# Kernel tuning notes

Measured on AMD Instinct MI355X. Metric: run time of the kernel, lower is better.

The kernel has to match this reference:

```python
"""Hybrid streaming-encoder trunk: DEPTH post-norm (DeepNorm) layers, each with
(1) a parallel-branch token mixer (stick-breaking attention branch + S5 diagonal
state-space branch, Griffin-style per-channel sigmoid-gated merge, one output
projection) and (2) a dense SwiGLU channel mixer; every sub-layer is modulated
by a per-sequence conditioning vector through adaLN shift / scale / gate.

Inputs:  x (BATCH, SEQ, D_MODEL) float32, c (BATCH, D_MODEL) float32, plus the
         per-layer parameters stacked along a leading DEPTH axis.
Output:  (BATCH, SEQ, D_MODEL).
"""
import math
import jax, jax.numpy as jnp
from jax import lax

D_MODEL = 1024
BATCH = 4
SEQ = 8192
DEPTH = 2

CHUNK = 64
Q_BLOCK = 128
SB_HEADS = 8
SB_HEAD_DIM = 64
SB_WIDTH = SB_HEADS * SB_HEAD_DIM
SSM_WIDTH = D_MODEL // 2
SSM_GROUP = 16
SSM_GROUPS = SSM_WIDTH // SSM_GROUP
SSM_STATE = 64
DT_MIN = 1e-3
DT_MAX = 1e-1
FFN_HIDDEN = ((8 * D_MODEL // 3 + 255) // 256) * 256
IN_SPLITS = (SB_WIDTH, 2 * SB_WIDTH, 3 * SB_WIDTH, 3 * SB_WIDTH + SSM_WIDTH,
             3 * SB_WIDTH + SSM_WIDTH + D_MODEL)
IN_COLS = 3 * SB_WIDTH + SSM_WIDTH + 2 * D_MODEL
N_MOD = 6
DEEPNORM_ALPHA = (2 * DEPTH) ** 0.25
DEEPNORM_BETA = (8 * DEPTH) ** -0.25
LN_EPS = 1e-5


def _normalize(x):
    """Parameter-free LayerNorm, statistics in float32."""
    xf = x.astype(jnp.float32)
    mu = jnp.mean(xf, axis=-1, keepdims=True)
    var = jnp.mean(jnp.square(xf - mu), axis=-1, keepdims=True)
    return ((xf - mu) * lax.rsqrt(var + LN_EPS)).astype(x.dtype)


def _layer_norm(x, g, b):
    return _normalize(x) * g + b


def stick_breaking_attention(q, k, v):
    """q, k, v: (B, S, H, Dh). Strictly causal stick-breaking attention.
    beta[t,s] = sigmoid(q_t.k_s / sqrt(Dh));
    A[t,s] = beta[t,s] * prod_{s<j<t} (1 - beta[t,j]), in log space.
    Returns (B, S, H*Dh)."""
    b, s, h, dh = q.shape
    nb = s // Q_BLOCK
    f32 = jnp.float32
    qb = q.astype(f32).reshape(b, nb, Q_BLOCK, h, dh).transpose(1, 0, 3, 2, 4)
    kt = k.astype(f32).transpose(0, 2, 1, 3)
    vt = v.astype(f32).transpose(0, 2, 1, 3)
    key_pos = jnp.arange(s, dtype=jnp.int32)
    scale = 1.0 / math.sqrt(dh)

    def one_block(args):
        q_blk, blk = args
        q_pos = blk * Q_BLOCK + jnp.arange(Q_BLOCK, dtype=jnp.int32)
        z = jnp.einsum('bhqd,bhkd->bhqk', q_blk, kt) * scale
        causal = key_pos[None, :] < q_pos[:, None]
        log_beta = jax.nn.log_sigmoid(z)
        log_one_minus = jnp.where(causal, log_beta - z, 0.0)
        after = lax.cumsum(log_one_minus, axis=3, reverse=True) - log_one_minus
        w = jnp.where(causal, jnp.exp(log_beta + after), 0.0)
        return jnp.einsum('bhqk,bhkd->bhqd', w, vt)

    out = lax.map(one_block, (qb, jnp.arange(nb, dtype=jnp.int32)))
    return out.transpose(1, 0, 3, 2, 4).reshape(b, s, h * dh).astype(v.dtype)


def s5_branch(u, a_re, a_im, log_dt, b_re, b_im, c_re, c_im, d_skip, w_glu, b_glu):
    """u: (B, S, SSM_WIDTH). Grouped MIMO diagonal complex SSM (S5), ZOH,
    scanned forward in time chunk by chunk (associative scan inside a chunk,
    carried state across chunks), then y = Re(C h) + D u, GELU, GLU."""
    f32 = jnp.float32
    c64 = jnp.complex64
    bsz, s, _ = u.shape
    n_chunks = s // CHUNK
    uf = u.astype(f32)
    lam = lax.complex(a_re.astype(f32), a_im.astype(f32))
    dt = jnp.exp(log_dt.astype(f32))[:, None]
    lam_dt = lam * dt
    lam_bar = jnp.exp(lam_dt)
    b_mat = lax.complex(b_re.astype(f32), b_im.astype(f32))
    b_bar = ((lam_bar - 1.0) / lam)[..., None] * b_mat
    c_mat = lax.complex(c_re.astype(f32), c_im.astype(f32))
    steps = jnp.arange(1, CHUNK + 1, dtype=f32)
    powers = jnp.exp(lam_dt[None] * steps[:, None, None].astype(c64))
    a_seq = jnp.broadcast_to(lam_bar[None, None], (CHUNK, bsz, SSM_GROUPS, SSM_STATE))

    u_chunks = uf.reshape(bsz, n_chunks, CHUNK, SSM_GROUPS, SSM_GROUP).transpose(1, 2, 0, 3, 4)

    def combine(left, right):
        a_l, b_l = left
        a_r, b_r = right
        return a_r * a_l, a_r * b_l + b_r

    def step(state, u_c):
        bu = jnp.einsum('gpc,lbgc->lbgp', b_bar, u_c.astype(c64))
        _, h_loc = lax.associative_scan(combine, (a_seq, bu), axis=0)
        h = h_loc + powers[:, None] * state[None]
        y = jnp.einsum('gcp,lbgp->lbgc', c_mat, h).real
        return h[-1], y

    state0 = jnp.zeros((bsz, SSM_GROUPS, SSM_STATE), c64)
    _, ys = lax.scan(step, state0, u_chunks)
    y = ys.transpose(2, 0, 1, 3, 4).reshape(bsz, s, SSM_WIDTH)
    y = y + d_skip.astype(f32) * uf
    y = jax.nn.gelu(y)
    y = y * jax.nn.sigmoid(y @ w_glu.astype(f32) + b_glu.astype(f32))
    return y.astype(u.dtype)


def token_mixer(h, w_in, w_sb_up, a_re, a_im, log_dt, b_re, b_im, c_re, c_im,
                d_skip, w_glu, b_glu, w_ssm_up, w_out):
    """Parallel branches on the same modulated input h (B,S,D)."""
    bsz, s, _ = h.shape
    proj = h @ w_in
    q, k, v, u, g_sb, g_ssm = jnp.split(proj, IN_SPLITS, axis=-1)
    shp = (bsz, s, SB_HEADS, SB_HEAD_DIM)
    y_sb = stick_breaking_attention(q.reshape(shp), k.reshape(shp), v.reshape(shp)) @ w_sb_up
    y_ssm = s5_branch(u, a_re, a_im, log_dt, b_re, b_im, c_re, c_im,
                      d_skip, w_glu, b_glu) @ w_ssm_up
    merged = jax.nn.sigmoid(g_sb) * y_sb + jax.nn.sigmoid(g_ssm) * y_ssm
    return merged @ w_out


def swiglu_ffn(h, w_ffn_in, w_ffn_out):
    gate, up = jnp.split(h @ w_ffn_in, 2, axis=-1)
    return (jax.nn.silu(gate) * up) @ w_ffn_out


def setup_inputs(seed: int = 0) -> dict:
    key = jax.random.key(seed)
    ks = jax.random.split(key, 32)
    f32 = jnp.float32

    def nrm(k, shape, scale):
        return jax.random.normal(k, shape, f32) * scale

    G, P, Cg = SSM_GROUPS, SSM_STATE, SSM_GROUP
    n = jnp.arange(P, dtype=f32)
    return {
        "x": nrm(ks[0], (BATCH, SEQ, D_MODEL), 1.0),
        "c": nrm(ks[1], (BATCH, D_MODEL), 1.0),
        "w_ada": nrm(ks[2], (DEPTH, D_MODEL, N_MOD * D_MODEL), 0.5 * D_MODEL ** -0.5),
        "b_ada": nrm(ks[3], (DEPTH, N_MOD * D_MODEL), 0.02),
        "w_in": nrm(ks[4], (DEPTH, D_MODEL, IN_COLS), D_MODEL ** -0.5),
        "w_sb_up": nrm(ks[5], (DEPTH, SB_WIDTH, D_MODEL), SB_WIDTH ** -0.5),
        "ssm_a_re": -0.5 + nrm(ks[6], (DEPTH, G, P), 0.01),
        "ssm_a_im": math.pi * n + nrm(ks[7], (DEPTH, G, P), 0.01),
        "ssm_log_dt": jax.random.uniform(ks[8], (DEPTH, G), f32,
                                         math.log(DT_MIN), math.log(DT_MAX)),
        "ssm_b_re": nrm(ks[9], (DEPTH, G, P, Cg), (2 * Cg) ** -0.5),
        "ssm_b_im": nrm(ks[10], (DEPTH, G, P, Cg), (2 * Cg) ** -0.5),
        "ssm_c_re": nrm(ks[11], (DEPTH, G, Cg, P), P ** -0.5),
        "ssm_c_im": nrm(ks[12], (DEPTH, G, Cg, P), P ** -0.5),
        "ssm_d": 1.0 + nrm(ks[13], (DEPTH, SSM_WIDTH), 0.1),
        "w_glu": nrm(ks[14], (DEPTH, SSM_WIDTH, SSM_WIDTH), SSM_WIDTH ** -0.5),
        "b_glu": nrm(ks[15], (DEPTH, SSM_WIDTH), 0.02),
        "w_ssm_up": nrm(ks[16], (DEPTH, SSM_WIDTH, D_MODEL), SSM_WIDTH ** -0.5),
        "w_out": nrm(ks[17], (DEPTH, D_MODEL, D_MODEL), D_MODEL ** -0.5 * DEEPNORM_BETA),
        "ln1_g": 1.0 + nrm(ks[18], (DEPTH, D_MODEL), 0.02),
        "ln1_b": nrm(ks[19], (DEPTH, D_MODEL), 0.02),
        "w_ffn_in": nrm(ks[20], (DEPTH, D_MODEL, 2 * FFN_HIDDEN), D_MODEL ** -0.5),
        "w_ffn_out": nrm(ks[21], (DEPTH, FFN_HIDDEN, D_MODEL), FFN_HIDDEN ** -0.5 * DEEPNORM_BETA),
        "ln2_g": 1.0 + nrm(ks[22], (DEPTH, D_MODEL), 0.02),
        "ln2_b": nrm(ks[23], (DEPTH, D_MODEL), 0.02),
    }


def reference(x, c, w_ada, b_ada, w_in, w_sb_up, ssm_a_re, ssm_a_im, ssm_log_dt,
              ssm_b_re, ssm_b_im, ssm_c_re, ssm_c_im, ssm_d, w_glu, b_glu,
              w_ssm_up, w_out, ln1_g, ln1_b, w_ffn_in, w_ffn_out, ln2_g, ln2_b):
    c_act = jax.nn.silu(c)
    for l in range(DEPTH):
        mod = c_act @ w_ada[l] + b_ada[l]
        sh_m, sc_m, g_m, sh_f, sc_f, g_f = [m[:, None, :] for m in jnp.split(mod, N_MOD, axis=-1)]
        h = _normalize(x) * (1.0 + sc_m) + sh_m
        y = token_mixer(h, w_in[l], w_sb_up[l], ssm_a_re[l], ssm_a_im[l], ssm_log_dt[l],
                        ssm_b_re[l], ssm_b_im[l], ssm_c_re[l], ssm_c_im[l], ssm_d[l],
                        w_glu[l], b_glu[l], w_ssm_up[l], w_out[l])
        x = _layer_norm(DEEPNORM_ALPHA * x + (1.0 + g_m) * y, ln1_g[l], ln1_b[l])
        h = _normalize(x) * (1.0 + sc_f) + sh_f
        y = swiglu_ffn(h, w_ffn_in[l], w_ffn_out[l])
        x = _layer_norm(DEEPNORM_ALPHA * x + (1.0 + g_f) * y, ln2_g[l], ln2_b[l])
    return x
```

## Files before the change

kernel.hip:

```cpp
#include <hip/hip_runtime.h>
#include <hip/hip_cooperative_groups.h>
#include <cstdio>
#include <cstdint>
namespace cg = cooperative_groups;

#define LAS __attribute__((address_space(3)))
typedef _Float16 f16;
typedef _Float16 f16x8 __attribute__((ext_vector_type(8)));
typedef _Float16 f16x4 __attribute__((ext_vector_type(4)));
typedef float f32x4 __attribute__((ext_vector_type(4)));
typedef float f32x16 __attribute__((ext_vector_type(16)));

constexpr int D = 1024, NB = 4, SEQ = 8192, M = NB * SEQ, NMOD = 6 * D;
constexpr int INC = 4096, FH = 2816;
constexpr float ALPHA = 1.41421356237309515f;
constexpr float LN_EPS = 1e-5f;
constexpr size_t MiB = 1u << 20;
constexpr size_t WS_WL = 29 * MiB;
constexpr size_t W_IN = 0, W_SBUP = 8 * MiB, W_GLU = 9 * MiB, W_SSMUP = 9 * MiB + MiB / 2, W_OUT = 10 * MiB + MiB / 2, W_FIN = 12 * MiB + MiB / 2, W_FOUT = 23 * MiB + MiB / 2;
constexpr size_t WS_SSM = 58 * MiB, WS_SSML = 10 * MiB + MiB / 2;
constexpr size_t S_TW = 0, S_W1 = 6 * MiB, S_KD = 10 * MiB;
constexpr size_t WS_MOD = 79 * MiB;
constexpr size_t MOD_BYTES = 2 * 4 * 6144 * 4;
constexpr size_t WS_BAR = WS_MOD + 256 * 1024, ZERO_BYTES = 256 * 1024 + 16 * 1024;
// ... 62 lines not shown
    Unit cur, nxt; int ui = 0;
    if (!S.next(0, cur)) return;
    f32x4 acc[2][2][4][2];
#pragma unroll
    for (int a = 0; a < 2; ++a)
#pragma unroll
        for (int b = 0; b < 2; ++b)
#pragma unroll
            for (int m = 0; m < 4; ++m)
#pragma unroll
                for (int n = 0; n < 2; ++n) acc[a][b][m][n] = (f32x4){0.f, 0.f, 0.f, 0.f};
    f16x8 At[4][2], B0[2][2], B1[2][2];
    const char* cA = (const char*)g.A + (size_t)cur.pm * tstepA; const char* cB = (const char*)g.Bt + (size_t)cur.pn * tstepB;
    PG8_STAGE(PG8_SB(0, 0), cB, voffB); PG8_STAGE(PG8_SB(0, 1), cB + hstepB, voffB); PG8_STAGE(PG8_SA(0, 0), cA, voffA); PG8_STAGE(PG8_SA(0, 1), cA + hstepA, voffA);
    if (wr == 1) PG8_BAR;
    PG8_WAIT_V(2); PG8_BAR;
    PG8_STAGE(PG8_SB(1, 0), cB + kstep, voffB); PG8_STAGE(PG8_SA(1, 0), cA + kstep, voffA); PG8_STAGE(PG8_SB(1, 1), cB + hstepB + kstep, voffB);
    PG8_WAIT_V(6); PG8_BAR;
    for (;;) {
        const bool has_next = S.next(ui + 1, nxt);
        const char* nA = has_next ? (const char*)g.A + (size_t)nxt.pm * tstepA : cA; const char* nB = has_next ? (const char*)g.Bt + (size_t)nxt.pn * tstepB : cB;
        for (int t = 0; t < nt; t += 2) {
            const bool last = (t == nt - 2);
            const char* a1 = cA + (size_t)(t + 1) * kstep;
            const char* a2 = last ? nA : cA + (size_t)(t + 2) * kstep; const char* b2 = last ? nB : cB + (size_t)(t + 2) * kstep;
            const char* a3 = a2 + kstep; const char* b3 = b2 + kstep;
            PG8_LDB(B0, 0, 0); PG8_LDB(B1, 0, 1); PG8_SCHED; PG8_LDA(At, 0, 0); PG8_STAGE(PG8_SA(1, 1), a1 + hstepA, voffA);
            PG8_WAIT_V(8); PG8_WAIT_L(0); PG8_BAR; PG8_MMA(0, 0, At, B0); PG8_MMA(0, 1, At, B1); PG8_BAR; PG8_SCHED;
            PG8_LDA(At, 0, 1); PG8_STAGE(PG8_SB(0, 0), b2, voffB); PG8_STAGE(PG8_SB(0, 1), b2 + hstepB, voffB); PG8_STAGE(PG8_SA(0, 0), a2, voffA);
            PG8_WAIT_V(8); PG8_WAIT_L(0); PG8_BAR; PG8_MMA(1, 0, At, B0); PG8_MMA(1, 1, At, B1); PG8_BAR; PG8_SCHED;
            PG8_LDB(B0, 1, 0); PG8_LDB(B1, 1, 1); PG8_SCHED; PG8_LDA(At, 1, 0); PG8_STAGE(PG8_SA(0, 1), a2 + hstepA, voffA);
            PG8_WAIT_V(8); PG8_WAIT_L(0); PG8_BAR; PG8_MMA(0, 0, At, B0); PG8_MMA(0, 1, At, B1); PG8_BAR; PG8_SCHED;
            PG8_LDA(At, 1, 1); PG8_STAGE(PG8_SB(1, 0), b3, voffB); PG8_STAGE(PG8_SB(1, 1), b3 + hstepB, voffB); PG8_STAGE(PG8_SA(1, 0), a3, voffA);
            PG8_WAIT_V(8); PG8_WAIT_L(0); PG8_BAR; PG8_MMA(1, 0, At, B0); PG8_MMA(1, 1, At, B1); PG8_BAR; PG8_SCHED;
        }
        if constexpr (ALIGN_EPI) { if (wr == 0) PG8_BAR; }
        { int l2 = (int)__builtin_amdgcn_mbcnt_hi(~0u, __builtin_amdgcn_mbcnt_lo(~0u, 0u)); asm volatile("" : "+v"(l2));
          E(acc, cur, wr, wc, l2 & 15, l2 >> 4); }
        if (!has_next) break;
#pragma unroll
        for (int a = 0; a < 2; ++a)
#pragma unroll
            for (int b = 0; b < 2; ++b)
#pragma unroll
                for (int m = 0; m < 4; ++m)
#pragma unroll
                    for (int n = 0; n < 2; ++n) acc[a][b][m][n] = (f32x4){0.f, 0.f, 0.f, 0.f};
        cur = nxt; cA = nA; cB = nB; ++ui;
        if constexpr (ALIGN_EPI) { if (wr == 1) PG8_BAR; }
    }
    PG8_WAIT_V(0);
    if constexpr (!ALIGN_EPI) { if (wr == 0) PG8_BAR; }
    PG8_BAR;
#undef PG8_SA
#undef PG8_SB
#undef PG8_STAGE
#undef PG8_LDA
#undef PG8_LDB
#undef PG8_MMA
#undef PG8_WAIT_V
#undef PG8_WAIT_L
#undef PG8_BAR
#undef PG8_SCHED
}
}
using pg8::Unit;
typedef const f32x4 (&AccRef)[2][2][4][2];

__device__ __forceinline__ float sigmoidf_(float x) { return 1.0f / (1.0f + __expf(-x)); }
__device__ __forceinline__ float gelu_tanh(float y) { const float t = 0.7978845608028654f * (y + 0.044715f * y * y * y); const float e = __expf(2.0f * t); const float th = 1.0f - 2.0f / (e + 1.0f); return 0.5f * y * (1.0f + th); }
__device__ __forceinline__ f16x4 cvt4(f32x4 v) { f16x4 o; o[0] = (f16)v[0]; o[1] = (f16)v[1]; o[2] = (f16)v[2]; o[3] = (f16)v[3]; return o; }
__device__ __forceinline__ float wave_sum(float v) {
#pragma unroll
    for (int o = 1; o < 64; o <<= 1) v += __shfl_xor(v, o);
    return v;
}
__device__ __forceinline__ void cexp_k(float re, float im, float k, float& er, float& ei) {
    const float mag = expf(k * re);
    float turns = k * im * 0.15915494309189535f; turns -= rintf(turns);
    const float ang = turns * 6.283185307179586f;
    er = mag * cosf(ang); ei = mag * sinf(ang);
}

struct EpiInProj {
    f16* Q; f16* Kb; f16* VT; f16* Ug; f16* SG;
    __device__ __forceinline__ void operator()(AccRef acc, const Unit& u, int wr, int wc, int fr, int fq) const {
        const int pn = u.pn, row0 = u.pm * 256 + wr * 64 + fr, cl0 = wc * 32 + 4 * fq;
        if (pn < 4) {
            f16* base = (pn < 2 ? Q : Kb) + (pn & 1) * 256 + cl0;
#pragma unroll
            for (int ai = 0; ai < 2; ++ai)
#pragma unroll
                for (int m = 0; m < 4; ++m) { f16* rp = base + (size_t)(row0 + ai * 128 + m * 16) * 512;
#pragma unroll
                    for (int bj = 0; bj < 2; ++bj)
#pragma unroll
                        for (int n = 0; n < 2; ++n) *(f16x4*)(rp + bj * 128 + n * 16) = cvt4(acc[ai][bj][m][n]); }
        } else if (pn < 6) {
#pragma unroll
            for (int ai = 0; ai < 2; ++ai)
#pragma unroll
                for (int m = 0; m < 4; ++m) { const int row = row0 + ai * 128 + m * 16, b = row >> 13, s = row & 8191;
#pragma unroll
                    for (int bj = 0; bj < 2; ++bj)
#pragma unroll
                        for (int n = 0; n < 2; ++n) { const int col = (pn - 4) * 256 + bj * 128 + n * 16 + cl0;
#pragma unroll
                            for (int j = 0; j < 4; ++j) VT[(size_t)(b * 512 + col + j) * 8192 + s] = (f16)acc[ai][bj][m][n][j]; } }
        } else if (pn < 8) {
#pragma unroll
            for (int ai = 0; ai < 2; ++ai)
#pragma unroll
                for (int m = 0; m < 4; ++m) { const int chunk = u.pm * 16 + ai * 8 + wr * 4 + m;
#pragma unroll
                    for (int bj = 0; bj < 2; ++bj)
#pragma unroll
                        for (int n = 0; n < 2; ++n) { const int g = (pn - 6) * 16 + bj * 8 + wc * 2 + n;
                            *(f16x4*)(Ug + (size_t)(g * 2048 + chunk) * 384 + fr * 16 + 4 * fq) = cvt4(acc[ai][bj][m][n]); } }
        } else {
            f16* base = SG + (pn - 8) * 256 + cl0;
#pragma unroll
            for (int ai = 0; ai < 2; ++ai)
#pragma unroll
                for (int m = 0; m < 4; ++m) { f16* rp = base + (size_t)(row0 + ai * 128 + m * 16) * 2048;
#pragma unroll
                    for (int bj = 0; bj < 2; ++bj)
#pragma unroll
                        for (int n = 0; n < 2; ++n) { const f32x4 v = acc[ai][bj][m][n]; f32x4 s; s[0] = sigmoidf_(v[0]); s[1] = sigmoidf_(v[1]); s[2] = sigmoidf_(v[2]); s[3] = sigmoidf_(v[3]);
                            *(f16x4*)(rp + bj * 128 + n * 16) = cvt4(s); } }
        }
    }
};
struct EpiSsm1 {
    float* S;
    __device__ __forceinline__ void operator()(AccRef acc, const Unit& u, int wr, int wc, int fr, int fq) const {
        const int row0 = u.pm * 256 + wr * 64 + fr;
#pragma unroll
        for (int ai = 0; ai < 2; ++ai)
#pragma unroll
            for (int m = 0; m < 4; ++m) { float* rp = S + (size_t)(row0 + ai * 128 + m * 16) * 128 + wc * 32 + 4 * fq;
#pragma unroll
                for (int n = 0; n < 2; ++n) *(f32x4*)(rp + n * 16) = acc[ai][0][m][n]; }
    }
};
struct EpiSsm3 {
    const f16* Ug; const float* dskip; f16* YS;
    __device__ __forceinline__ void operator()(AccRef acc, const Unit& u, int wr, int wc, int fr, int fq) const {
        const int g = u.pn, trow0 = u.pm * 256 + wr * 64 + fr;
        const f32x4 dv = *(const f32x4*)(dskip + 16 * g + 4 * fq);
#pragma unroll
        for (int ai = 0; ai < 2; ++ai)
#pragma unroll
            for (int m = 0; m < 4; ++m) { const int trow = trow0 + ai * 128 + m * 16, chunk = trow - g * 2048;
#pragma unroll
                for (int bj = 0; bj < 2; ++bj)
#pragma unroll
                    for (int n = 0; n < 2; ++n) { const int i = bj * 8 + wc * 2 + n;
                        const f16x4 uv = *(const f16x4*)(Ug + (size_t)trow * 384 + i * 16 + 4 * fq);
                        const f32x4 a = acc[ai][bj][m][n]; f32x4 y;
#pragma unroll
                        for (int j = 0; j < 4; ++j) y[j] = gelu_tanh(a[j] + dv[j] * (float)uv[j]);
                        *(f16x4*)(YS + (size_t)(chunk * 16 + i) * 512 + 16 * g + 4 * fq) = cvt4(y); } }
    }
};
struct EpiGlu {
    const f16* YS; const float* bias; f16* S5;
// ... 215 lines not shown
#define XB_SPIN_CAP (1u << 22)
__device__ __forceinline__ unsigned xb_ld(unsigned* p)              { return __hip_atomic_load(p, __ATOMIC_RELAXED, __HIP_MEMORY_SCOPE_AGENT); }
__device__ __forceinline__ unsigned xb_add(unsigned* p, unsigned v) { return __hip_atomic_fetch_add(p, v, __ATOMIC_RELAXED, __HIP_MEMORY_SCOPE_AGENT); }
__device__ __forceinline__ unsigned xb_xcc_id() { return (unsigned)__builtin_amdgcn_s_getreg((3 << 11) | 20) & 0xFu; }
#define XB_SPIN(cond, bar) do { unsigned _sp = 0; while (cond) { __builtin_amdgcn_s_sleep(1); \
    if ((++_sp & 255u) == 0u) { if (xb_ld(&(bar)[XB_TMO])) break; if (_sp > XB_SPIN_CAP) { atomicAdd(&(bar)[XB_TMO], 1u); break; } } } } while (0)
struct XcdBarrier { unsigned* bar; unsigned x; volatile LAS unsigned* st; };
__device__ __forceinline__ void xcd_barrier_complete(unsigned* bar, unsigned x, unsigned& nloc, unsigned& nx) {
    const unsigned G = gridDim.x * gridDim.y * gridDim.z;
    unsigned sum, cnt, mine, sp = 0u;
    for (;;) {
        sum = 0u; cnt = 0u; mine = 0u;
#pragma unroll
        for (unsigned j = 0; j < 16; ++j) { const unsigned c = xb_ld(&bar[XB_XCNT(j)]); sum += c; cnt += (c > 0u) ? 1u : 0u; mine = (j == x) ? c : mine; }
        if (sum == G) break;
        __builtin_amdgcn_s_sleep(1);
        if ((++sp & 255u) == 0u) { if (xb_ld(&bar[XB_TMO])) break; if (sp > XB_SPIN_CAP) { atomicAdd(&bar[XB_TMO], 1u); break; } }
    }
    nloc = mine > 0u ? mine : 1u; nx = cnt > 0u ? cnt : 1u;
}
__device__ __forceinline__ void xcd_barrier(const XcdBarrier& b, bool t0) {
    asm volatile("s_waitcnt vmcnt(0)" ::: "memory");
    __syncthreads();
    if (t0) {
        unsigned* bar = b.bar;
        __builtin_amdgcn_s_waitcnt(0);
        unsigned nloc = b.st[0], nx = b.st[1];
        if (nloc == 0u) { xcd_barrier_complete(bar, b.x, nloc, nx); b.st[0] = nloc; b.st[1] = nx; }
        const unsigned old = xb_add(&bar[XB_XSUB(b.x)], 1u);
        const unsigned gen = old / nloc;
        if (old + 1u == (gen + 1u) * nloc) {
            __builtin_amdgcn_fence(__ATOMIC_RELEASE, "agent");
            asm volatile("s_waitcnt vmcnt(0)" ::: "memory");
            const unsigned og = xb_add(&bar[XB_TOP], 1u);
            const unsigned tg = og / nx;
            if (og + 1u == (tg + 1u) * nx) xb_add(&bar[XB_TOPGEN], 1u);
            else XB_SPIN(xb_ld(&bar[XB_TOPGEN]) == tg, bar);
            __builtin_amdgcn_fence(__ATOMIC_ACQUIRE, "agent");
            xb_add(&bar[XB_XGEN(b.x)], 1u);
            asm volatile("s_waitcnt vmcnt(0)" ::: "memory");
        } else {
            XB_SPIN(xb_ld(&bar[XB_XGEN(b.x)]) == gen, bar);
            __builtin_amdgcn_fence(__ATOMIC_ACQUIRE, "agent");
            asm volatile("s_waitcnt vmcnt(0)" ::: "memory");
        }
    }
    __syncthreads();
}

struct Args { const float* in[24]; float* out; unsigned char* ws; };
enum { I_X = 0, I_C, I_WADA, I_BADA, I_WIN, I_WSBUP, I_ARE, I_AIM, I_LOGDT, I_BRE, I_BIM, I_CRE, I_CIM, I_DSKIP, I_WGLU, I_BGLU, I_WSSMUP, I_WOUT, I_LN1G, I_LN1B, I_WFIN, I_WFOUT, I_LN2G, I_LN2B };

template <class T> __device__ __forceinline__ T* opq(T* p) { asm volatile("" : "+s"(p)); return p; }
#define PHASE_BEGIN unsigned char* ws = opq(a.ws); float* DOUT = opq(a.out); int wv_ = wave_s; asm volatile("" : "+s"(wv_)); int tid = (wv_ << 6) | (int)__builtin_amdgcn_mbcnt_hi(~0u, __builtin_amdgcn_mbcnt_lo(~0u, 0u)); asm volatile("" : "+v"(tid)); \
    const int lane = tid & 63, wave = __builtin_amdgcn_readfirstlane(tid >> 6), gw = bid * 8 + wave, gtid = bid * 512 + tid; (void)lane; (void)wave; (void)gw; (void)gtid; (void)DOUT; (void)ws;

__global__ void __launch_bounds__(512, 2) mk_fwd(Args a) {
    extern __shared__ __attribute__((aligned(16))) unsigned char lds_raw[];
    LAS unsigned char* lds = (LAS unsigned char*)lds_raw;
    cg::grid_group grid = cg::this_grid();
    const int G = gridDim.x, bid = blockIdx.x, NGW = G * 8, NT = G * 512;
    const int wave_s = __builtin_amdgcn_readfirstlane((int)threadIdx.x >> 6);
    const unsigned xcc_s = xb_xcc_id();
    if (threadIdx.x < 2) ((volatile LAS unsigned*)(lds + 131072))[threadIdx.x] = 0u;
    if (threadIdx.x == 0) (void)xb_add((unsigned*)(a.ws + WS_BAR) + XB_XCNT(xcc_s), 1u);
    __syncthreads();
#define is_t0() (wave_s == 0 && __builtin_amdgcn_mbcnt_hi(~0u, __builtin_amdgcn_mbcnt_lo(~0u, 0u)) == 0u)

    {
        PHASE_BEGIN
        float* mod = (float*)(ws + WS_MOD);
        LAS float* scr = (LAS float*)(lds + wave * 16384);
        constexpr int I0 = 16 * 128, I1 = 8 * 32, I2 = 8 * 16, I3 = 8 * 32, I4 = 16 * 32, I5 = 16 * 176, I6 = 44 * 32, IL = I0 + I1 + I2 + I3 + I4 + I5 + I6;
        for (int it = gw; it < 2 * IL; it += NGW) {
            const int l = it / IL; int r = it % IL; unsigned char* wl = ws + (size_t)l * WS_WL;
            if (r < I0) { transpose_item(a.in[I_WIN] + (size_t)l * D * INC, D, INC, (f16*)(wl + W_IN), 0, scr, r, lane); continue; } r -= I0;
            if (r < I1) { transpose_item(a.in[I_WSBUP] + (size_t)l * 512 * D, 512, D, (f16*)(wl + W_SBUP), 0, scr, r, lane); continue; } r -= I1;
            if (r < I2) { transpose_item(a.in[I_WGLU] + (size_t)l * 512 * 512, 512, 512, (f16*)(wl + W_GLU), 0, scr, r, lane); continue; } r -= I2;
            if (r < I3) { transpose_item(a.in[I_WSSMUP] + (size_t)l * 512 * D, 512, D, (f16*)(wl + W_SSMUP), 0, scr, r, lane); continue; } r -= I3;
            if (r < I4) { transpose_item(a.in[I_WOUT] + (size_t)l * D * D, D, D, (f16*)(wl + W_OUT), 0, scr, r, lane); continue; } r -= I4;
            if (r < I5) { transpose_item(a.in[I_WFIN] + (size_t)l * D * 2 * FH, D, 2 * FH, (f16*)(wl + W_FIN), 1, scr, r, lane); continue; } r -= I5;
            transpose_item(a.in[I_WFOUT] + (size_t)l * FH * D, FH, D, (f16*)(wl + W_FOUT), 0, scr, r, lane);
        }
        for (int it = gw; it < 1536; it += NGW) {
            const int l = it / 768, r = it % 768, jb = r >> 3, kc = r & 7, j = jb * 64 + lane;
            const float* w = a.in[I_WADA] + (size_t)l * D * NMOD + (size_t)(kc * 128) * NMOD + j;
            const float* cc = a.in[I_C] + kc * 128;
            float a0 = 0.f, a1 = 0.f, a2 = 0.f, a3 = 0.f;
            for (int k = 0; k < 128; ++k) {
                const float wv = w[(size_t)k * NMOD];
                const float c0 = cc[k], c1 = cc[D + k], c2 = cc[2 * D + k], c3 = cc[3 * D + k];
                a0 += c0 * sigmoidf_(c0) * wv; a1 += c1 * sigmoidf_(c1) * wv; a2 += c2 * sigmoidf_(c2) * wv; a3 += c3 * sigmoidf_(c3) * wv;
            }
            if (kc == 0) { const float bv = a.in[I_BADA][l * NMOD + j]; a0 += bv; a1 += bv; a2 += bv; a3 += bv; }
            atomicAdd(mod + (size_t)(l * 4 + 0) * NMOD + j, a0); atomicAdd(mod + (size_t)(l * 4 + 1) * NMOD + j, a1);
            atomicAdd(mod + (size_t)(l * 4 + 2) * NMOD + j, a2); atomicAdd(mod + (size_t)(l * 4 + 3) * NMOD + j, a3);
        }
        for (int rep_ = 0; rep_ < REP_TABLES; ++rep_) {
        for (int e = gtid; e < 2 * 32 * 65536; e += NT) {
            const int col = e & 255, row = (e >> 8) & 255, lg = e >> 16;
            float val = 0.f;
            if (row < 128) {
                const int p = row & 63, isim = row >> 6, j = col >> 4, ci = col & 15;
                const float are = a.in[I_ARE][lg * 64 + p], aim = a.in[I_AIM][lg * 64 + p], dt = expf(a.in[I_LOGDT][lg]);
                float lr, li; cexp_k(are * dt, aim * dt, 1.0f, lr, li);
                const float nr = lr - 1.0f, ni = li, den = 1.0f / (are * are + aim * aim);
                const float cr = (nr * are + ni * aim) * den, ci_ = (ni * are - nr * aim) * den;
                float pr, pi; cexp_k(are * dt, aim * dt, (float)(15 - j), pr, pi);
                const float qr = pr * cr - pi * ci_, qi = pr * ci_ + pi * cr;
                const float br = a.in[I_BRE][(size_t)(lg * 64 + p) * 16 + ci], bi = a.in[I_BIM][(size_t)(lg * 64 + p) * 16 + ci];
                val = isim ? (qr * bi + qi * br) : (qr * br - qi * bi);
            }
            const int l = lg >> 5, g = lg & 31;
            ((f16*)(ws + WS_SSM + (size_t)l * WS_SSML + S_W1))[((size_t)(g * 256 + row)) * 256 + col] = (f16)val;
        }
        for (int e = gtid; e < 2 * 32 * 32768; e += NT) {
            const int c2 = e & 127, row = (e >> 7) & 255, lg = e >> 15;
            const int p = c2 & 63, isim = c2 >> 6, i = row >> 4, co = row & 15;
            const float are = a.in[I_ARE][lg * 64 + p], aim = a.in[I_AIM][lg * 64 + p], dt = expf(a.in[I_LOGDT][lg]);
            float pr, pi; cexp_k(are * dt, aim * dt, (float)(i + 1), pr, pi);
            const float cr = a.in[I_CRE][(size_t)(lg * 16 + co) * 64 + p], ci_ = a.in[I_CIM][(size_t)(lg * 16 + co) * 64 + p];
            const float val = isim ? -(cr * pi + ci_ * pr) : (cr * pr - ci_ * pi);
            const int l = lg >> 5, g = lg & 31;
            ((f16*)(ws + WS_SSM + (size_t)l * WS_SSML + S_TW))[((size_t)(g * 256 + row)) * 384 + 256 + c2] = (f16)val;
        }
        for (int e = gtid; e < 2 * 32 * 16 * 16; e += NT) {
            const int co = e & 15, d = (e >> 4) & 15, lg = e >> 8;
            const float dt = expf(a.in[I_LOGDT][lg]);
            float accv[16];
#pragma unroll
            for (int ci = 0; ci < 16; ++ci) accv[ci] = 0.f;
            for (int p = 0; p < 64; ++p) {
                const float are = a.in[I_ARE][lg * 64 + p], aim = a.in[I_AIM][lg * 64 + p];
                float lr, li; cexp_k(are * dt, aim * dt, 1.0f, lr, li);
                const float nr = lr - 1.0f, ni = li, den = 1.0f / (are * are + aim * aim);
                const float cr = (nr * are + ni * aim) * den, ci_ = (ni * are - nr * aim) * den;
                float pr, pi; cexp_k(are * dt, aim * dt, (float)d, pr, pi);
                const float qr = pr * cr - pi * ci_, qi = pr * ci_ + pi * cr;
                const float c_r = a.in[I_CRE][(size_t)(lg * 16 + co) * 64 + p], c_i = a.in[I_CIM][(size_t)(lg * 16 + co) * 64 + p];
                const float er = c_r * qr - c_i * qi, ei = c_r * qi + c_i * qr;
                const float* brp = a.in[I_BRE] + (size_t)(lg * 64 + p) * 16; const float* bip = a.in[I_BIM] + (size_t)(lg * 64 + p) * 16;
#pragma unroll
                for (int ci = 0; ci < 16; ++ci) accv[ci] += er * brp[ci] - ei * bip[ci];
            }
            const int l = lg >> 5, g = lg & 31;
            float* kd = (float*)(ws + WS_SSM + (size_t)l * WS_SSML + S_KD) + ((size_t)((g * 16 + d) * 16 + co)) * 16;
#pragma unroll
            for (int ci = 0; ci < 16; ++ci) kd[ci] = accv[ci];
        }
        }
    }
    grid.sync();
    {
        PHASE_BEGIN
        const float* mod = (const float*)(ws + WS_MOD); f16* XN = (f16*)(ws + WS_XN);
        for (int rep_ = 0; rep_ < REP_ROW; ++rep_) for (int m = gw; m < M; m += NGW) { const int b = m >> 13; const float* mb = mod + (size_t)b * NMOD;
            row_mod(a.in[I_X] + (size_t)m * D, mb, mb + D, XN + (size_t)m * D, lane); }
        for (int e = gtid; e < 2 * 32 * 65536; e += NT) {
            const int col = e & 255, row = (e >> 8) & 255, lg = e >> 16, l = lg >> 5, g = lg & 31;
            const int i = row >> 4, co = row & 15, j = col >> 4, ci = col & 15;
            float val = 0.f;
            if (j <= i) val = ((const float*)(ws + WS_SSM + (size_t)l * WS_SSML + S_KD))[((size_t)((g * 16 + (i - j)) * 16 + co)) * 16 + ci];
            ((f16*)(ws + WS_SSM + (size_t)l * WS_SSML + S_TW))[((size_t)(g * 256 + row)) * 384 + col] = (f16)val;
        }
    }
    GSYNC();

#pragma unroll 1
    for (int l = 0; l < 2; ++l) {
        { PHASE_BEGIN
          pg8::Gemm g{(const f16*)(ws + WS_XN), (const f16*)(ws + (size_t)l * WS_WL + W_IN), D, D, D}; pg8::StaticOrder S; S.init(M, INC, G, bid);
          EpiInProj E{(f16*)(ws + WS_Q), (f16*)(ws + WS_K), (f16*)(ws + WS_VT), (f16*)(ws + WS_UG), (f16*)(ws + WS_SG)};
          pg8::gemm_phase<EpiInProj, pg8::StaticOrder, true>(lds, g, S, E, wave); }
        GSYNC();
        { PHASE_BEGIN
          for (int rep_ = 0; rep_ < REP_ATTN; ++rep_) for (int u = gw; u < 8192; u += NGW) attn_unit((const f16*)(ws + WS_Q), (const f16*)(ws + WS_K), (const f16*)(ws + WS_VT), (f16*)(ws + WS_O), u >> 8, u & 255, lane); }
        __syncthreads();
        { PHASE_BEGIN
          pg8::Gemm g{(const f16*)(ws + WS_UG), (const f16*)(ws + WS_SSM + (size_t)l * WS_SSML + S_W1), 256, 384, 256}; pg8::GroupOrder S{G, bid};
          EpiSsm1 E{(float*)(ws + WS_S)};
          pg8::gemm_phase<EpiSsm1, pg8::GroupOrder, false>(lds, g, S, E, wave); }
        GSYNC();
        { PHASE_BEGIN
          for (int rep_ = 0; rep_ < REP_SCAN; ++rep_) if (wave == 0 && bid < 128) {
            const float* Sb = (const float*)(ws + WS_S); f16* Ug = (f16*)(ws + WS_UG);
            const int b = bid >> 5, g = bid & 31, lg = l * 32 + g, p = lane;
            const float are = a.in[I_ARE][lg * 64 + p], aim = a.in[I_AIM][lg * 64 + p], dt = expf(a.in[I_LOGDT][lg]);
            float ar, ai; cexp_k(are * dt, aim * dt, 16.0f, ar, ai);
            float sr = 0.f, si = 0.f;
            const size_t row0 = (size_t)g * 2048 + (size_t)b * 512;
            for (int c0 = 0; c0 < 512; c0 += 8) {
                float vr[8], vi[8];
#pragma unroll
                for (int q = 0; q < 8; ++q) { const float* sp = Sb + (row0 + c0 + q) * 128 + p; vr[q] = sp[0]; vi[q] = sp[64]; }
#pragma unroll
                for (int q = 0; q < 8; ++q) {
                    f16* up = Ug + (row0 + c0 + q) * 384 + 256 + p; up[0] = (f16)sr; up[64] = (f16)si;
                    const float nr = ar * sr - ai * si + vr[q], ni = ar * si + ai * sr + vi[q]; sr = nr; si = ni;
                }
            }
          } }
        GSYNC();
        { PHASE_BEGIN
          pg8::Gemm g{(const f16*)(ws + WS_UG), (const f16*)(ws + WS_SSM + (size_t)l * WS_SSML + S_TW), 384, 384, 384}; pg8::GroupOrder S{G, bid};
          EpiSsm3 E{(const f16*)(ws + WS_UG), a.in[I_DSKIP] + l * 512, (f16*)(ws + WS_YS)};
          pg8::gemm_phase<EpiSsm3, pg8::GroupOrder, false>(lds, g, S, E, wave); }
        GSYNC();
        { PHASE_BEGIN
          pg8::Gemm g{(const f16*)(ws + WS_YS), (const f16*)(ws + (size_t)l * WS_WL + W_GLU), 512, 512, 512}; pg8::StaticOrder S; S.init(M, 512, G, bid);
          EpiGlu E{(const f16*)(ws + WS_YS), a.in[I_BGLU] + l * 512, (f16*)(ws + WS_S5)};
          pg8::gemm_phase<EpiGlu, pg8::StaticOrder, true>(lds, g, S, E, wave); }
        { PHASE_BEGIN
          pg8::Gemm g{(const f16*)(ws + WS_O), (const f16*)(ws + (size_t)l * WS_WL + W_SBUP), 512, 512, 512}; pg8::StaticOrder S; S.init(M, D, G, bid);
          EpiUp<false> E{(const f16*)(ws + WS_SG), 0, nullptr, (f16*)(ws + WS_TMP)};
          pg8::gemm_phase<EpiUp<false>, pg8::StaticOrder, true>(lds, g, S, E, wave); }
        GSYNC();
        { PHASE_BEGIN
          pg8::Gemm g{(const f16*)(ws + WS_S5), (const f16*)(ws + (size_t)l * WS_WL + W_SSMUP), 512, 512, 512}; pg8::StaticOrder S; S.init(M, D, G, bid);
          EpiUp<true> E{(const f16*)(ws + WS_SG), 1024, (const f16*)(ws + WS_TMP), (f16*)(ws + WS_MRG)};
          pg8::gemm_phase<EpiUp<true>, pg8::StaticOrder, true>(lds, g, S, E, wave); }
        GSYNC();
        { PHASE_BEGIN
          pg8::Gemm g{(const f16*)(ws + WS_MRG), (const f16*)(ws + (size_t)l * WS_WL + W_OUT), D, D, D}; pg8::StaticOrder S; S.init(M, D, G, bid);
          EpiRes E{l == 0 ? a.in[I_X] : (const float*)DOUT, (const float*)(ws + WS_MOD) + (size_t)l * 4 * NMOD + 2 * D, DOUT};
          pg8::gemm_phase<EpiRes, pg8::StaticOrder, true>(lds, g, S, E, wave); }
        GSYNC();
        { PHASE_BEGIN
          const float* modl = (const float*)(ws + WS_MOD) + (size_t)l * 4 * NMOD; f16* XN = (f16*)(ws + WS_XN);
          for (int m = gw; m < M; m += NGW) { const int b = m >> 13; const float* mb = modl + (size_t)b * NMOD;
            row_ln2(DOUT + (size_t)m * D, a.in[I_LN1G] + l * D, a.in[I_LN1B] + l * D, DOUT + (size_t)m * D, true, mb + 3 * D, mb + 4 * D, XN + (size_t)m * D, lane); } }
        GSYNC();
        { PHASE_BEGIN
          pg8::Gemm g{(const f16*)(ws + WS_XN), (const f16*)(ws + (size_t)l * WS_WL + W_FIN), D, D, D}; pg8::StaticOrder S; S.init(M, 2 * FH, G, bid);
          EpiFfnIn E{(f16*)(ws + WS_H)};
          pg8::gemm_phase<EpiFfnIn, pg8::StaticOrder, true>(lds, g, S, E, wave); }
        GSYNC();
        { PHASE_BEGIN
          pg8::Gemm g{(const f16*)(ws + WS_H), (const f16*)(ws + (size_t)l * WS_WL + W_FOUT), FH, FH, FH}; pg8::StaticOrder S; S.init(M, D, G, bid);
          EpiRes E{DOUT, (const float*)(ws + WS_MOD) + (size_t)l * 4 * NMOD + 5 * D, (float*)(ws + WS_R2)};
          pg8::gemm_phase<EpiRes, pg8::StaticOrder, true>(lds, g, S, E, wave); }
        GSYNC();
        { PHASE_BEGIN
          const float* modn = (const float*)(ws + WS_MOD) + (size_t)4 * NMOD; f16* XN = (f16*)(ws + WS_XN); const float* R2 = (const float*)(ws + WS_R2);
          for (int m = gw; m < M; m += NGW) { const int b = m >> 13; const float* mb = modn + (size_t)b * NMOD;
            row_ln2(R2 + (size_t)m * D, a.in[I_LN2G] + l * D, a.in[I_LN2B] + l * D, DOUT + (size_t)m * D, l == 0, mb, mb + D, XN + (size_t)m * D, lane); } }
        if (l == 0) GSYNC();
// ... 24 lines not shown
```

Baseline: 3.379 ms.

## Restructure SSM table precompute to remove redundant transcendentals and vectorize stores

New measurement: 3.231 ms. -4.4%, faster.

```diff
diff --git a/kernel.hip b/kernel.hip
--- a/kernel.hip
+++ b/kernel.hip
@@ -168,6 +168,12 @@
     er = mag * cosf(ang); ei = mag * sinf(ang);
 }
 
+__device__ __forceinline__ void cexp_fast(float re, float im, float k, float& er, float& ei) {
+    const float mag = __expf(k * re);
+    float turns = k * im * 0.15915494309189535f; turns -= rintf(turns);
+    er = mag * __builtin_amdgcn_cosf(turns); ei = mag * __builtin_amdgcn_sinf(turns);
+}
+
 struct EpiInProj {
     f16* Q; f16* Kb; f16* VT; f16* Ug; f16* SG;
     __device__ __forceinline__ void operator()(AccRef acc, const Unit& u, int wr, int wc, int fr, int fq) const {
@@ -549,72 +555,82 @@
             if (r < I5) { transpose_item(a.in[I_WFIN] + (size_t)l * D * 2 * FH, D, 2 * FH, (f16*)(wl + W_FIN), 1, scr, r, lane); continue; } r -= I5;
             transpose_item(a.in[I_WFOUT] + (size_t)l * FH * D, FH, D, (f16*)(wl + W_FOUT), 0, scr, r, lane);
         }
-        for (int it = gw; it < 1536; it += NGW) {
-            const int l = it / 768, r = it % 768, jb = r >> 3, kc = r & 7, j = jb * 64 + lane;
-            const float* w = a.in[I_WADA] + (size_t)l * D * NMOD + (size_t)(kc * 128) * NMOD + j;
-            const float* cc = a.in[I_C] + kc * 128;
+        for (int it = gw; it < 2 * 96 * 16; it += NGW) {
+            const int l = it / 1536, r = it % 1536, jb = r >> 4, kc = r & 15, j = jb * 64 + lane;
+            const float* w = a.in[I_WADA] + (size_t)l * D * NMOD + (size_t)(kc * 64) * NMOD + j;
+            const float* cc = a.in[I_C] + kc * 64;
             float a0 = 0.f, a1 = 0.f, a2 = 0.f, a3 = 0.f;
-            for (int k = 0; k < 128; ++k) {
-                const float wv = w[(size_t)k * NMOD];
-                const float c0 = cc[k], c1 = cc[D + k], c2 = cc[2 * D + k], c3 = cc[3 * D + k];
-                a0 += c0 * sigmoidf_(c0) * wv; a1 += c1 * sigmoidf_(c1) * wv; a2 += c2 * sigmoidf_(c2) * wv; a3 += c3 * sigmoidf_(c3) * wv;
+#pragma unroll 1
+            for (int k0 = 0; k0 < 64; k0 += 16) {
+                float wv[16];
+#pragma unroll
+                for (int q = 0; q < 16; ++q) wv[q] = w[(size_t)(k0 + q) * NMOD];
+#pragma unroll
+                for (int q = 0; q < 16; ++q) {
+                    const float c0 = cc[k0 + q], c1 = cc[D + k0 + q], c2 = cc[2 * D + k0 + q], c3 = cc[3 * D + k0 + q];
+                    a0 += c0 * sigmoidf_(c0) * wv[q]; a1 += c1 * sigmoidf_(c1) * wv[q]; a2 += c2 * sigmoidf_(c2) * wv[q]; a3 += c3 * sigmoidf_(c3) * wv[q];
+                }
             }
             if (kc == 0) { const float bv = a.in[I_BADA][l * NMOD + j]; a0 += bv; a1 += bv; a2 += bv; a3 += bv; }
             atomicAdd(mod + (size_t)(l * 4 + 0) * NMOD + j, a0); atomicAdd(mod + (size_t)(l * 4 + 1) * NMOD + j, a1);
             atomicAdd(mod + (size_t)(l * 4 + 2) * NMOD + j, a2); atomicAdd(mod + (size_t)(l * 4 + 3) * NMOD + j, a3);
         }
-        for (int rep_ = 0; rep_ < REP_TABLES; ++rep_) {
-        for (int e = gtid; e < 2 * 32 * 65536; e += NT) {
-            const int col = e & 255, row = (e >> 8) & 255, lg = e >> 16;
-            float val = 0.f;
-            if (row < 128) {
-                const int p = row & 63, isim = row >> 6, j = col >> 4, ci = col & 15;
-                const float are = a.in[I_ARE][lg * 64 + p], aim = a.in[I_AIM][lg * 64 + p], dt = expf(a.in[I_LOGDT][lg]);
-                float lr, li; cexp_k(are * dt, aim * dt, 1.0f, lr, li);
+        for (int e = gtid; e < 2 * 32 * 64 * 16; e += NT) {
+            const int j = e & 15, p = (e >> 4) & 63, lg = e >> 10, l = lg >> 5, g = lg & 31;
+            const float are = a.in[I_ARE][lg * 64 + p], aim = a.in[I_AIM][lg * 64 + p], dt = __expf(a.in[I_LOGDT][lg]);
+            const f32x4* brp = (const f32x4*)(a.in[I_BRE] + (size_t)(lg * 64 + p) * 16); const f32x4* bip = (const f32x4*)(a.in[I_BIM] + (size_t)(lg * 64 + p) * 16);
+            f32x4 br[4], bi[4];
+#pragma unroll
+            for (int q = 0; q < 4; ++q) { br[q] = brp[q]; bi[q] = bip[q]; }
+            float lr, li; cexp_fast(are * dt, aim * dt, 1.0f, lr, li);
+            const float nr = lr - 1.0f, ni = li, den = 1.0f / (are * are + aim * aim);
+            const float cr = (nr * are + ni * aim) * den, ci_ = (ni * are - nr * aim) * den;
+            float pr, pi; cexp_fast(are * dt, aim * dt, (float)(15 - j), pr, pi);
+            const float qr = pr * cr - pi * ci_, qi = pr * ci_ + pi * cr;
+            f16x8 o[4];
+#pragma unroll
+            for (int q = 0; q < 4; ++q)
+#pragma unroll
+                for (int t = 0; t < 4; ++t) { o[q >> 1][(q & 1) * 4 + t] = (f16)(qr * br[q][t] - qi * bi[q][t]); o[2 + (q >> 1)][(q & 1) * 4 + t] = (f16)(qr * bi[q][t] + qi * br[q][t]); }
+            f16* w1 = (f16*)(ws + WS_SSM + (size_t)l * WS_SSML + S_W1) + ((size_t)(g * 256 + p)) * 256 + 16 * j;
+            *(f16x8*)(w1) = o[0]; *(f16x8*)(w1 + 8) = o[1]; *(f16x8*)(w1 + 64 * 256) = o[2]; *(f16x8*)(w1 + 64 * 256 + 8) = o[3];
+        }
+        for (int e = gtid; e < 2 * 32 * 128 * 32; e += NT) {
+            const int c8 = e & 31, row = 128 + ((e >> 5) & 127), lg = e >> 12, l = lg >> 5, g = lg & 31;
+            f16x8 z;
+#pragma unroll
+            for (int t = 0; t < 8; ++t) z[t] = (f16)0.f;
+            *(f16x8*)((f16*)(ws + WS_SSM + (size_t)l * WS_SSML + S_W1) + ((size_t)(g * 256 + row)) * 256 + 8 * c8) = z;
+        }
+        for (int e = gtid; e < 2 * 32 * 16 * 64; e += NT) {
+            const int p = e & 63, i = (e >> 6) & 15, lg = e >> 10, l = lg >> 5, g = lg & 31;
+            const float are = a.in[I_ARE][lg * 64 + p], aim = a.in[I_AIM][lg * 64 + p], dt = __expf(a.in[I_LOGDT][lg]);
+            float cr[16], cim[16];
+#pragma unroll
+            for (int co = 0; co < 16; ++co) { cr[co] = a.in[I_CRE][(size_t)(lg * 16 + co) * 64 + p]; cim[co] = a.in[I_CIM][(size_t)(lg * 16 + co) * 64 + p]; }
+            float pr, pi; cexp_fast(are * dt, aim * dt, (float)(i + 1), pr, pi);
+            f16* tw = (f16*)(ws + WS_SSM + (size_t)l * WS_SSML + S_TW) + ((size_t)(g * 256 + 16 * i)) * 384 + 256 + p;
+#pragma unroll
+            for (int co = 0; co < 16; ++co) { tw[(size_t)co * 384] = (f16)(cr[co] * pr - cim[co] * pi); tw[(size_t)co * 384 + 64] = (f16)(-(cr[co] * pi + cim[co] * pr)); }
+        }
+        for (int e = gtid; e < 2 * 32 * 16 * 256; e += NT) {
+            const int ci = e & 15, co = (e >> 4) & 15, d = (e >> 8) & 15, lg = e >> 12;
+            const float dt = __expf(a.in[I_LOGDT][lg]);
+            float accv = 0.f;
+#pragma unroll 8
+            for (int p = 0; p < 64; ++p) {
+                const float are = a.in[I_ARE][lg * 64 + p], aim = a.in[I_AIM][lg * 64 + p];
+                const float c_r = a.in[I_CRE][(size_t)(lg * 16 + co) * 64 + p], c_i = a.in[I_CIM][(size_t)(lg * 16 + co) * 64 + p];
+                const float b_r = a.in[I_BRE][(size_t)(lg * 64 + p) * 16 + ci], b_i = a.in[I_BIM][(size_t)(lg * 64 + p) * 16 + ci];
+                float lr, li; cexp_fast(are * dt, aim * dt, 1.0f, lr, li);
                 const float nr = lr - 1.0f, ni = li, den = 1.0f / (are * are + aim * aim);
                 const float cr = (nr * are + ni * aim) * den, ci_ = (ni * are - nr * aim) * den;
-                float pr, pi; cexp_k(are * dt, aim * dt, (float)(15 - j), pr, pi);
+                float pr, pi; cexp_fast(are * dt, aim * dt, (float)d, pr, pi);
                 const float qr = pr * cr - pi * ci_, qi = pr * ci_ + pi * cr;
-                const float br = a.in[I_BRE][(size_t)(lg * 64 + p) * 16 + ci], bi = a.in[I_BIM][(size_t)(lg * 64 + p) * 16 + ci];
-                val = isim ? (qr * bi + qi * br) : (qr * br - qi * bi);
+                const float er = c_r * qr - c_i * qi, ei = c_r * qi + c_i * qr;
+                accv += er * b_r - ei * b_i;
             }
-            const int l = lg >> 5, g = lg & 31;
-            ((f16*)(ws + WS_SSM + (size_t)l * WS_SSML + S_W1))[((size_t)(g * 256 + row)) * 256 + col] = (f16)val;
-        }
-        for (int e = gtid; e < 2 * 32 * 32768; e += NT) {
-            const int c2 = e & 127, row = (e >> 7) & 255, lg = e >> 15;
-            const int p = c2 & 63, isim = c2 >> 6, i = row >> 4, co = row & 15;
-            const float are = a.in[I_ARE][lg * 64 + p], aim = a.in[I_AIM][lg * 64 + p], dt = expf(a.in[I_LOGDT][lg]);
-            float pr, pi; cexp_k(are * dt, aim * dt, (float)(i + 1), pr, pi);
-            const float cr = a.in[I_CRE][(size_t)(lg * 16 + co) * 64 + p], ci_ = a.in[I_CIM][(size_t)(lg * 16 + co) * 64 + p];
-            const float val = isim ? -(cr * pi + ci_ * pr) : (cr * pr - ci_ * pi);
-            const int l = lg >> 5, g = lg & 31;
-            ((f16*)(ws + WS_SSM + (size_t)l * WS_SSML + S_TW))[((size_t)(g * 256 + row)) * 384 + 256 + c2] = (f16)val;
-        }
-        for (int e = gtid; e < 2 * 32 * 16 * 16; e += NT) {
-            const int co = e & 15, d = (e >> 4) & 15, lg = e >> 8;
-            const float dt = expf(a.in[I_LOGDT][lg]);
-            float accv[16];
-#pragma unroll
-            for (int ci = 0; ci < 16; ++ci) accv[ci] = 0.f;
-            for (int p = 0; p < 64; ++p) {
-                const float are = a.in[I_ARE][lg * 64 + p], aim = a.in[I_AIM][lg * 64 + p];
-                float lr, li; cexp_k(are * dt, aim * dt, 1.0f, lr, li);
-                const float nr = lr - 1.0f, ni = li, den = 1.0f / (are * are + aim * aim);
-                const float cr = (nr * are + ni * aim) * den, ci_ = (ni * are - nr * aim) * den;
-                float pr, pi; cexp_k(are * dt, aim * dt, (float)d, pr, pi);
-                const float qr = pr * cr - pi * ci_, qi = pr * ci_ + pi * cr;
-                const float c_r = a.in[I_CRE][(size_t)(lg * 16 + co) * 64 + p], c_i = a.in[I_CIM][(size_t)(lg * 16 + co) * 64 + p];
-                const float er = c_r * qr - c_i * qi, ei = c_r * qi + c_i * qr;
-                const float* brp = a.in[I_BRE] + (size_t)(lg * 64 + p) * 16; const float* bip = a.in[I_BIM] + (size_t)(lg * 64 + p) * 16;
-#pragma unroll
-                for (int ci = 0; ci < 16; ++ci) accv[ci] += er * brp[ci] - ei * bip[ci];
-            }
-            const int l = lg >> 5, g = lg & 31;
-            float* kd = (float*)(ws + WS_SSM + (size_t)l * WS_SSML + S_KD) + ((size_t)((g * 16 + d) * 16 + co)) * 16;
-#pragma unroll
-            for (int ci = 0; ci < 16; ++ci) kd[ci] = accv[ci];
-        }
+            ((float*)(ws + WS_SSM + (size_t)(lg >> 5) * WS_SSML + S_KD))[e & 131071] = accv;
         }
     }
     grid.sync();
@@ -623,12 +639,18 @@
         const float* mod = (const float*)(ws + WS_MOD); f16* XN = (f16*)(ws + WS_XN);
         for (int rep_ = 0; rep_ < REP_ROW; ++rep_) for (int m = gw; m < M; m += NGW) { const int b = m >> 13; const float* mb = mod + (size_t)b * NMOD;
             row_mod(a.in[I_X] + (size_t)m * D, mb, mb + D, XN + (size_t)m * D, lane); }
-        for (int e = gtid; e < 2 * 32 * 65536; e += NT) {
-            const int col = e & 255, row = (e >> 8) & 255, lg = e >> 16, l = lg >> 5, g = lg & 31;
-            const int i = row >> 4, co = row & 15, j = col >> 4, ci = col & 15;
-            float val = 0.f;
-            if (j <= i) val = ((const float*)(ws + WS_SSM + (size_t)l * WS_SSML + S_KD))[((size_t)((g * 16 + (i - j)) * 16 + co)) * 16 + ci];
-            ((f16*)(ws + WS_SSM + (size_t)l * WS_SSML + S_TW))[((size_t)(g * 256 + row)) * 384 + col] = (f16)val;
+        for (int e = gtid; e < 2 * 32 * 256 * 32; e += NT) {
+            const int c8 = e & 31, row = (e >> 5) & 255, lg = e >> 13, l = lg >> 5, g = lg & 31;
+            const int i = row >> 4, co = row & 15, j = c8 >> 1, ci0 = (c8 & 1) * 8;
+            f16x8 o;
+            if (j <= i) { const f32x4* kp = (const f32x4*)((const float*)(ws + WS_SSM + (size_t)l * WS_SSML + S_KD) + ((size_t)((g * 16 + (i - j)) * 16 + co)) * 16 + ci0);
+                const f32x4 k0 = kp[0], k1 = kp[1];
+#pragma unroll
+                for (int t = 0; t < 4; ++t) { o[t] = (f16)k0[t]; o[4 + t] = (f16)k1[t]; } }
+            else {
+#pragma unroll
+                for (int t = 0; t < 8; ++t) o[t] = (f16)0.f; }
+            *(f16x8*)((f16*)(ws + WS_SSM + (size_t)l * WS_SSML + S_TW) + ((size_t)(g * 256 + row)) * 384 + 8 * c8) = o;
         }
     }
     GSYNC();
```
